# Optimization experiments

Hardware: AMD Instinct MI355X
Metric: run time of the kernel (lower is better)

Reference implementation:

```python
import math
import jax, jax.numpy as jnp
from jax import lax


D_MODEL = 2048
BATCH = 4
SEQ = 4096
DEPTH = 4

GRID_W = 64
CTX_LEN = 256
BRANCH_WIDTH = D_MODEL // 2
N_BRANCH = 3
A_DH = 64
A_DV = 2 * A_DH
A_HEADS = BRANCH_WIDTH // A_DV
A_QK_WIDTH = A_HEADS * 2 * A_DH
A_SCALE = A_DH ** -0.5
A_Q_BLOCK = 128
ROPE_THETA = 10000.0
ROPE_PAIRS = A_DH // 4
LAMBDA_STD = 0.1
B_CHUNK = 128
B_GROUPS = 8
B_GDIM = BRANCH_WIDTH // B_GROUPS
C_WINDOWS = (2, 4, 8, 16)
C_GROUPS = len(C_WINDOWS)
C_GDIM = BRANCH_WIDTH // C_GROUPS
FFN_HIDDEN = ((8 * D_MODEL + 3 * 256 - 1) // (3 * 256)) * 256
ALPHA = (2 * DEPTH) ** 0.25
BETA = (8 * DEPTH) ** -0.25
LN_EPS = 1e-6
Q_OFF = 0
K_OFF = Q_OFF + A_QK_WIDTH
V_OFF = K_OFF + A_QK_WIDTH
V_END = V_OFF + BRANCH_WIDTH
BU_OFF = V_END
C_OFF = BU_OFF + 2 * BRANCH_WIDTH
G_OFF = C_OFF + BRANCH_WIDTH
IN_WIDTH = G_OFF + N_BRANCH * D_MODEL


f32 = jnp.float32


def norm_only(x):
    xf = x.astype(f32)
    mu = jnp.mean(xf, -1, keepdims=True)
    var = jnp.mean(jnp.square(xf - mu), -1, keepdims=True)
    return ((xf - mu) * lax.rsqrt(var + LN_EPS)).astype(x.dtype)


def layer_norm(x, g, b):
    xf = x.astype(f32)
    mu = jnp.mean(xf, -1, keepdims=True)
    var = jnp.mean(jnp.square(xf - mu), -1, keepdims=True)
    return ((xf - mu) * lax.rsqrt(var + LN_EPS) * g + b).astype(x.dtype)


def rms_norm(x, g):
    xf = x.astype(f32)
    return (xf * lax.rsqrt(jnp.mean(jnp.square(xf), -1, keepdims=True) + LN_EPS) * g).astype(x.dtype)


def adaln(cond, w, b, n_chunks):
    width = n_chunks * D_MODEL
    return jax.nn.silu(cond) @ w[:, :width] + b[:width]


def axial_rope_tables(row, col):
    inv = ROPE_THETA ** (-jnp.arange(ROPE_PAIRS, dtype=f32) / ROPE_PAIRS)
    ang = jnp.stack([row.astype(f32)[:, None] * inv, col.astype(f32)[:, None] * inv], axis=1)
    return jnp.cos(ang), jnp.sin(ang)


def apply_rope(x, cos, sin):
    xr = x.reshape(x.shape[:-1] + (2, 2, ROPE_PAIRS)).astype(f32)
    x1, x2 = xr[..., 0, :], xr[..., 1, :]
    cb, sb = cos[:, None, None], sin[:, None, None]
    out = jnp.stack([x1 * cb - x2 * sb, x1 * sb + x2 * cb], axis=-2)
    return out.reshape(x.shape).astype(x.dtype)


def heads_qk(z):
    return z.reshape(z.shape[0], z.shape[1], A_HEADS, 2, A_DH)


def heads_v(z):
    return z.reshape(z.shape[0], z.shape[1], A_HEADS, A_DV)


def diff_attention(q, k, v, lam):
    s = jnp.einsum('bqhmd,bkhmd->bhmqk', q, k).astype(f32) * A_SCALE
    p = jax.nn.softmax(s, axis=-1)
    a = (p[:, :, 0] - lam * p[:, :, 1]).astype(v.dtype)
    return jnp.einsum('bhqk,bkhd->bqhd', a, v)


def latent_diff_attention(q, k, v, lam):
    bsz, n, h, m, d = q.shape
    nblk = n // A_Q_BLOCK
    qb = jnp.moveaxis(q.reshape(bsz, nblk, A_Q_BLOCK, h, m, d), 1, 0)
    ob = lax.map(lambda blk: diff_attention(blk, k, v, lam), qb)
    return jnp.moveaxis(ob, 0, 1).reshape(bsz, n, h, v.shape[-1])


def diff_post(o, g, lam_init):
    o = rms_norm(o, g) * (1.0 - lam_init)
    return o.reshape(o.shape[0], o.shape[1], BRANCH_WIDTH)


def gmlp_branch(z_uv, ln_g, ln_b, w_s, b_s):
    z = jax.nn.gelu(z_uv, approximate=False)
    u, v = z[..., :BRANCH_WIDTH], z[..., BRANCH_WIDTH:]
    v = layer_norm(v, ln_g, ln_b)
    bsz, n, _ = v.shape
    v = v.reshape(bsz, n // B_CHUNK, B_CHUNK, B_GROUPS, B_GDIM)
    s = jnp.einsum('gij,bnjgc->bnigc', w_s, v) + b_s.T[:, :, None]
    return u * s.reshape(bsz, n, BRANCH_WIDTH)


def pool_branch(z, w_pool, scale):
    bsz, n, _ = z.shape
    zf = z.reshape(bsz, n, C_GROUPS, C_GDIM).astype(f32)
    cs = jnp.concatenate([jnp.zeros_like(zf[:, :1]), jnp.cumsum(zf, axis=1)], axis=1)
    t = jnp.arange(n)
    pooled = []
    for g, w in enumerate(C_WINDOWS):
        lo = jnp.clip(t - w // 2, 0, n)
        hi = jnp.clip(t - w // 2 + w, 0, n)
        cs_g = cs[:, :, g]
        pooled.append((cs_g[:, hi] - cs_g[:, lo]) / (hi - lo).astype(f32)[None, :, None])
    d = (jnp.stack(pooled, axis=2) - zf).astype(z.dtype)
    y = jnp.einsum('blgc,gcd->blgd', d, w_pool)
    return y.reshape(bsz, n, BRANCH_WIDTH) * scale


def merge_branches(z_gate, y_a, y_b, y_c, w_branch, w_out):
    bsz, n, _ = z_gate.shape
    ys = jnp.stack([y_a, y_b, y_c], axis=2)
    proj = jnp.einsum('blnw,nwd->blnd', ys, w_branch)
    gates = jax.nn.sigmoid(z_gate.reshape(bsz, n, N_BRANCH, D_MODEL))
    return jnp.sum(gates * proj, axis=2) @ w_out


def swiglu(h, w_gu, w_down):
    z = h @ w_gu
    return (jax.nn.silu(z[..., :FFN_HIDDEN]) * z[..., FFN_HIDDEN:]) @ w_down


def setup_inputs(seed: int = 0) -> dict:
    key = jax.random.key(seed)
    ks = jax.random.split(key, 24)

    def nrm(k, shape, scale):
        return jax.random.normal(k, shape, f32) * scale

    return {
        'x': nrm(ks[0], (BATCH, SEQ, D_MODEL), 1.0),
        'c': nrm(ks[1], (BATCH, D_MODEL), 1.0),
        'ctx': nrm(ks[2], (BATCH, CTX_LEN, D_MODEL), 1.0),
        'c_ctx': nrm(ks[3], (D_MODEL,), 1.0),
        'w_ada': nrm(ks[4], (DEPTH, D_MODEL, 6 * D_MODEL), 0.5 * D_MODEL ** -0.5),
        'b_ada': nrm(ks[5], (DEPTH, 6 * D_MODEL), 0.02),
        'w_in': nrm(ks[6], (DEPTH, D_MODEL, IN_WIDTH), D_MODEL ** -0.5),
        'lam_qk': nrm(ks[7], (DEPTH, 4, A_DH), LAMBDA_STD),
        'subln_g': 1.0 + nrm(ks[8], (DEPTH, A_DV), 0.1),
        'gmlp_ln_g': 1.0 + nrm(ks[9], (DEPTH, BRANCH_WIDTH), 0.1),
        'gmlp_ln_b': nrm(ks[10], (DEPTH, BRANCH_WIDTH), 0.02),
        'w_spatial': nrm(ks[11], (DEPTH, B_GROUPS, B_CHUNK, B_CHUNK), B_CHUNK ** -0.5),
        'b_spatial': 1.0 + nrm(ks[12], (DEPTH, B_GROUPS, B_CHUNK), 0.1),
        'w_pool': nrm(ks[13], (DEPTH, C_GROUPS, C_GDIM, C_GDIM), C_GDIM ** -0.5),
        'pool_scale': 1.0 + nrm(ks[14], (DEPTH, BRANCH_WIDTH), 0.1),
        'w_branch': nrm(ks[15], (DEPTH, N_BRANCH, BRANCH_WIDTH, D_MODEL), BRANCH_WIDTH ** -0.5),
        'w_out': nrm(ks[16], (DEPTH, D_MODEL, D_MODEL), BETA * D_MODEL ** -0.5),
        'ln1_g': 1.0 + nrm(ks[17], (DEPTH, D_MODEL), 0.1),
        'ln1_b': nrm(ks[18], (DEPTH, D_MODEL), 0.02),
        'w_gu': nrm(ks[19], (DEPTH, D_MODEL, 2 * FFN_HIDDEN), D_MODEL ** -0.5),
        'w_down': nrm(ks[20], (DEPTH, FFN_HIDDEN, D_MODEL), BETA * FFN_HIDDEN ** -0.5),
        'ln2_g': 1.0 + nrm(ks[21], (DEPTH, D_MODEL), 0.1),
        'ln2_b': nrm(ks[22], (DEPTH, D_MODEL), 0.02),
    }


def reference(x, c, ctx, c_ctx, w_ada, b_ada, w_in, lam_qk, subln_g, gmlp_ln_g, gmlp_ln_b,
              w_spatial, b_spatial, w_pool, pool_scale, w_branch, w_out, ln1_g, ln1_b,
              w_gu, w_down, ln2_g, ln2_b):
    n_lat = x.shape[1]
    rows = n_lat // GRID_W
    row = jnp.repeat(jnp.arange(rows), GRID_W)
    col = jnp.tile(jnp.arange(GRID_W), rows)
    cos, sin = axial_rope_tables(row, col)

    x = norm_only(x)
    ctx = norm_only(ctx)

    for l in range(DEPTH):
        last = l == DEPTH - 1
        lam_init = 0.8 - 0.6 * math.exp(-0.3 * l)
        lq = lam_qk[l].astype(f32)
        lam = jnp.exp(jnp.sum(lq[0] * lq[1])) - jnp.exp(jnp.sum(lq[2] * lq[3])) + lam_init

        sh_m, sc_m, g_m, sh_f, sc_f, g_f = jnp.split(adaln(c, w_ada[l], b_ada[l], 6)[:, None, :], 6, axis=-1)
        n_ctx_mod = 2 if last else 6
        mods_c = jnp.split(adaln(c_ctx, w_ada[l], b_ada[l], n_ctx_mod), n_ctx_mod, axis=-1)

        h = x * (1.0 + sc_m) + sh_m
        hc = ctx * (1.0 + mods_c[1]) + mods_c[0]
        z = h @ w_in[l]
        if last:
            zc_kv = hc @ w_in[l][:, K_OFF:V_END]
        else:
            zc = hc @ w_in[l]
            zc_kv = zc[..., K_OFF:V_END]
        k_c = heads_qk(zc_kv[..., :A_QK_WIDTH])
        v_c = heads_v(zc_kv[..., A_QK_WIDTH:])

        q = apply_rope(heads_qk(z[..., Q_OFF:K_OFF]), cos, sin)
        k = apply_rope(heads_qk(z[..., K_OFF:V_OFF]), cos, sin)
        v = heads_v(z[..., V_OFF:V_END])
        k_all = jnp.concatenate([k_c, k], axis=1)
        v_all = jnp.concatenate([v_c, v], axis=1)
        y_a = diff_post(latent_diff_attention(q, k_all, v_all, lam), subln_g[l], lam_init)
        y_b = gmlp_branch(z[..., BU_OFF:C_OFF], gmlp_ln_g[l], gmlp_ln_b[l], w_spatial[l], b_spatial[l])
        y_c = pool_branch(z[..., C_OFF:G_OFF], w_pool[l], pool_scale[l])
        out = merge_branches(z[..., G_OFF:], y_a, y_b, y_c, w_branch[l], w_out[l])
        x = layer_norm(ALPHA * x + g_m * out, ln1_g[l], ln1_b[l])

        hf = x * (1.0 + sc_f) + sh_f
        x = layer_norm(ALPHA * x + g_f * swiglu(hf, w_gu[l], w_down[l]), ln2_g[l], ln2_b[l])

        if not last:
            _, _, g_mc, sh_fc, sc_fc, g_fc = mods_c
            q_c = heads_qk(zc[..., Q_OFF:K_OFF])
            y_ac = diff_post(diff_attention(q_c, k_c, v_c, lam), subln_g[l], lam_init)
            y_bc = gmlp_branch(zc[..., BU_OFF:C_OFF], gmlp_ln_g[l], gmlp_ln_b[l], w_spatial[l], b_spatial[l])
            y_cc = pool_branch(zc[..., C_OFF:G_OFF], w_pool[l], pool_scale[l])
            out_c = merge_branches(zc[..., G_OFF:], y_ac, y_bc, y_cc, w_branch[l], w_out[l])
            ctx = layer_norm(ALPHA * ctx + g_mc * out_c, ln1_g[l], ln1_b[l])
            hfc = ctx * (1.0 + sc_fc) + sh_fc
            ctx = layer_norm(ALPHA * ctx + g_fc * swiglu(hfc, w_gu[l], w_down[l]), ln2_g[l], ln2_b[l])

    return x
```

## Files before the change

kernel.hip:

```cpp
#include <hip/hip_runtime.h>
#include <cstdio>
#include <cstdint>
#include <cmath>
namespace pg8 {
#define PG8_LAS __attribute__((address_space(3)))
typedef unsigned short bf16_t;
typedef short bf16x8 __attribute__((ext_vector_type(8)));
typedef float f32x4 __attribute__((ext_vector_type(4)));
typedef unsigned u32x4 __attribute__((ext_vector_type(4)));
constexpr int BM = 256, BK = 64, HALF = 128, HTB = HALF * BK * 2  , STAGE_BYTES = 8 * HTB, NXCD = 8, WGM = 4;

__host__ __device__ __forceinline__ int lds_byte(int r, int c) { const int st = (r >> 4) * 2 + (c >> 5), rr = r & 15, cc = c & 31, ob = rr * 64 + cc * 2; return st * 1024 + (ob ^ (((ob >> 9) & 1) << 5)); }
__host__ __device__ __forceinline__ void stage_rc(int b, int& R, int& C) { const int st = b / 1024, sb = b % 1024, swz = sb ^ (((sb >> 9) & 1) << 5); R = (st >> 1) * 16 + swz / 64; C = (st & 1) * 32 + (swz % 64) / 2; }
__host__ __device__ __forceinline__ int perm32(int rho) { const int n = rho >> 4, i = rho & 15; return 8 * (i >> 2) + 4 * n + (i & 3); }

struct Unit { int pm, pn, ka; };
struct Gemm { const bf16_t* A; const bf16_t* Bt; int M, N, K, lda, ldb; };

struct StaticOrder {
    int nM, nN, nwg, G, c, wgm;
    __host__ __device__ void init(int M, int N, int G_, int c_, int wgm_ = WGM) { nM = M / BM; nN = N / BM; nwg = nM * nN; G = G_; c = c_; wgm = wgm_; }
    __host__ __device__ bool next(int i, Unit& u) const {
        const long L = (long)i * G + c; if (L >= nwg) return false;
        int wgid = (int)L; { const int q = nwg / NXCD, r = nwg % NXCD, xcd = wgid % NXCD, off = wgid / NXCD; wgid = (xcd < r ? xcd * (q + 1) : r * (q + 1) + (xcd - r) * q) + off; }
// ... 575 lines not shown
    }
    __syncthreads();
}
__device__ __forceinline__ void cvt_layer(Frame& F, int l, int gw, int NGW) {
    LAS float* scr = (LAS float*)(F.lds + __builtin_amdgcn_readfirstlane(F.ltid() >> 6) * 16384);
    for (int it = gw; it < CV_LAYER; it += NGW) cvt_dispatch(F, l * CV_LAYER + it, scr);
}
__device__ __forceinline__ void mods_reduce_layer(Frame& F, int l) {
    const int gt = F.vcu * NWAVES * 64 + F.ltid(), NGT = F.G * NWAVES * 64;
    for (int i = gt; i < 5 * (INW / 4); i += NGT) { const int g = i / (INW / 4), j = (i - g * (INW / 4)) * 4;
        f32x4 sm = *(const f32x4*)(F.b_ada + (size_t)l * INW + j);
#pragma unroll
        for (int ks = 0; ks < 16; ++ks) sm += *(const f32x4*)(F.modp + (((size_t)ks * 4 + l) * 5 + g) * INW + j);
        *(f32x4*)(F.mods + ((size_t)l * 5 + g) * INW + j) = sm; }
}
__device__ __forceinline__ void phase_a1(Frame& F) {
    const int gw = F.vcu * NWAVES + __builtin_amdgcn_readfirstlane(F.ltid() >> 6), NGW = F.G * NWAVES;
#pragma nounroll
    for (int l = 0; l < (TAILWORK ? 1 : DEPTH); ++l) ada_partial_layer(F, l, gw, NGW);
#pragma nounroll
    for (int l = 0; l < (TAILWORK ? 1 : DEPTH); ++l) cvt_layer(F, l, gw, NGW);
    for (int it = gw; it < (DEPTH * 8 * 128 * 128) / 512; it += NGW) { const size_t e = (size_t)it * 512 + (F.ltid() & 63) * 8;
        const f32x4 a = *(const f32x4*)(F.w_sp + e), b = *(const f32x4*)(F.w_sp + e + 4);
        v4u o; o.x = pk2(a[0], a[1]); o.y = pk2(a[2], a[3]); o.z = pk2(b[0], b[1]); o.w = pk2(b[2], b[3]); *(v4u*)(F.Wsp + e) = o; }
    if (gw == 0) {
        for (int e = (F.ltid() & 63); e < 1024; e += 64) { const int pos = e >> 4, pr = e & 15;
            const double ang = (double)pos * rope_inv(pr); const double twopi = 6.283185307179586476925286766559;
            const double kq = __builtin_rint(ang / twopi); const double rr = ang - kq * twopi; const double r2 = rr * rr;
            double sn = 1.0, cs = 1.0;
#pragma unroll
            for (int n = 14; n >= 1; --n) { sn = 1.0 - sn * r2 / (double)((2 * n) * (2 * n + 1)); cs = 1.0 - cs * r2 / (double)((2 * n - 1) * (2 * n)); }
            sn *= rr;
            F.rope[2 * e] = (float)cs; F.rope[2 * e + 1] = (float)sn; }
    }
}
__device__ __forceinline__ void phase_a2(Frame& F) {
#pragma nounroll
    for (int l = 0; l < (TAILWORK ? 1 : DEPTH); ++l) mods_reduce_layer(F, l); }
__device__ __forceinline__ void ln_row(const float* src, const bf16* tadd, const float* part, int npart, const float* gam, const float* bet, float* xo, float xs, bf16* ho, const float* sc, const float* sh, int lane) {
    f32x4 v[8]; float s = 0.f;
#pragma unroll
    for (int j = 0; j < 8; ++j) v[j] = __builtin_nontemporal_load((const GAS f32x4*)(src + 4 * lane + 256 * j));
    if (tadd) {
#pragma unroll
        for (int j = 0; j < 8; ++j) { const v2u t2 = *(const GAS v2u*)(tadd + 4 * lane + 256 * j); v[j] += (f32x4){bflo(t2.x), bfhi(t2.x), bflo(t2.y), bfhi(t2.y)}; } }
    for (int p = 0; p < npart; ++p) {
#pragma unroll
        for (int j = 0; j < 8; ++j) v[j] += __builtin_nontemporal_load((const GAS f32x4*)(part + (size_t)p * 1024 * D + 4 * lane + 256 * j)); }
#pragma unroll
    for (int j = 0; j < 8; ++j) s += (v[j][0] + v[j][1]) + (v[j][2] + v[j][3]);
    const float mean = wave_sum(s) * (1.f / D); float s2 = 0.f;
#pragma unroll
    for (int j = 0; j < 8; ++j) { v[j] = v[j] - mean; s2 += (v[j][0] * v[j][0] + v[j][1] * v[j][1]) + (v[j][2] * v[j][2] + v[j][3] * v[j][3]); }
    const float rstd = 1.0f / sqrtf(wave_sum(s2) * (1.f / D) + LN_EPS);
#pragma unroll
    for (int j = 0; j < 8; ++j) { const int col = 4 * lane + 256 * j; f32x4 xn = v[j] * rstd;
        if (gam) xn = xn * *(const f32x4*)(gam + col) + *(const f32x4*)(bet + col);
        if (xo) __builtin_nontemporal_store(xn * xs, (GAS f32x4*)(xo + col));
        if (ho) { const f32x4 hv = xn * (1.0f + *(const f32x4*)(sc + col)) + *(const f32x4*)(sh + col); v2u o; o.x = pk2(hv[0], hv[1]); o.y = pk2(hv[2], hv[3]); __builtin_nontemporal_store(o, (GAS v2u*)(ho + col)); } }
}
__device__ __forceinline__ int row_group(int row) { return row < MLAT ? (row >> 12) : 4; }
__device__ __forceinline__ void phase_a3(Frame& F) {
    const int gw = F.vcu * NWAVES + __builtin_amdgcn_readfirstlane(F.ltid() >> 6), NGW = F.G * NWAVES;
    for (int row = gw; row < MTOT; row += NGW) { const float* src = row < MLAT ? F.x + (size_t)row * D : F.ctx + (size_t)(row - MLAT) * D; const float* md = F.mods + (size_t)row_group(row) * INW;
        ln_row(src, nullptr, nullptr, 0, nullptr, nullptr, F.X + (size_t)row * D, ALPHA, F.HA + (size_t)row * D, md + D, md, (F.ltid() & 63)); }
}
#ifndef LN_NT
#define LN_NT 1
#endif
#if LN_NT
#define LN_LD(p) __builtin_nontemporal_load(p)
#define LN_ST(p, v) __builtin_nontemporal_store((v), (p))
#else
#define LN_LD(p) (*(p))
#define LN_ST(p, v) (*(p) = (v))
#endif
__device__ __forceinline__ void ln_finish(f32x4 (&v)[8], const float* gam, const float* bet, float* xo, float xs, bf16* ho, const float* sc, const float* sh, int lane) {
    float s = 0.f;
#pragma unroll
    for (int j = 0; j < 8; ++j) s += (v[j][0] + v[j][1]) + (v[j][2] + v[j][3]);
    const float mean = wave_sum(s) * (1.f / D); float s2 = 0.f;
#pragma unroll
    for (int j = 0; j < 8; ++j) { v[j] = v[j] - mean; s2 += (v[j][0] * v[j][0] + v[j][1] * v[j][1]) + (v[j][2] * v[j][2] + v[j][3] * v[j][3]); }
    const float rstd = 1.0f / sqrtf(wave_sum(s2) * (1.f / D) + LN_EPS);
#pragma unroll
    for (int j = 0; j < 8; ++j) { const int col = 4 * lane + 256 * j; f32x4 xn = v[j] * rstd;
        xn = xn * *(const f32x4*)(gam + col) + *(const f32x4*)(bet + col);
        if (xo) LN_ST((GAS f32x4*)(xo + col), xn * xs);
        if (ho) { const f32x4 hv = xn * (1.0f + *(const f32x4*)(sc + col)) + *(const f32x4*)(sh + col); v2u o; o.x = pk2(hv[0], hv[1]); o.y = pk2(hv[2], hv[3]); LN_ST((GAS v2u*)(ho + col), o); } }
}
__device__ __forceinline__ void phase_ln(Frame& F, const float* gam, const float* bet, int nrows, bool to_out, bool want_h, int lm, int moff, int nsplit, bool dry = false) {
    const int gw = F.vcu * NWAVES + __builtin_amdgcn_readfirstlane(F.ltid() >> 6), NGW = F.G * NWAVES; const int lane = F.ltid() & 63;
    f32x4 xa[8]; v2u ta[8];
    int row = gw;
    if (row < MLAT) {
#pragma unroll
        for (int j = 0; j < 8; ++j) { xa[j] = LN_LD((const GAS f32x4*)(F.X + (size_t)row * D + 4 * lane + 256 * j)); ta[j] = LN_LD((const GAS v2u*)(F.Y + (size_t)row * D + 4 * lane + 256 * j)); } }
    for (; row < MLAT; row += NGW) {
        f32x4 v[8];
#pragma unroll
        for (int j = 0; j < 8; ++j) v[j] = xa[j] + (f32x4){bflo(ta[j].x), bfhi(ta[j].x), bflo(ta[j].y), bfhi(ta[j].y)};
        const int nx = row + NGW;
        if (nx < MLAT) {
#pragma unroll
            for (int j = 0; j < 8; ++j) { xa[j] = LN_LD((const GAS f32x4*)(F.X + (size_t)nx * D + 4 * lane + 256 * j)); ta[j] = LN_LD((const GAS v2u*)(F.Y + (size_t)nx * D + 4 * lane + 256 * j)); } }
        const float* md = F.mods + ((size_t)lm * 5 + (row >> 12)) * INW + moff;
        ln_finish(v, gam, bet, dry ? (float*)(F.Z + (size_t)134 * MiB) + (size_t)row * D : (to_out ? F.out + (size_t)row * D : F.X + (size_t)row * D), to_out ? 1.0f : ALPHA, want_h ? (dry ? F.MG : F.HA) + (size_t)row * D : nullptr, md + D, md, lane);
    }
    for (; row < nrows; row += NGW) { const float* md = F.mods + ((size_t)lm * 5 + 4) * INW + moff;
        ln_row(F.X + (size_t)row * D, nullptr, (const float*)(F.Z + (size_t)100 * MiB) + (size_t)(row - MLAT) * D, nsplit, gam, bet, dry ? (float*)(F.Z + (size_t)134 * MiB) + (size_t)row * D : (to_out ? F.out + (size_t)row * D : F.X + (size_t)row * D), to_out ? 1.0f : ALPHA, want_h ? (dry ? F.MG : F.HA) + (size_t)row * D : nullptr, md + D, md, lane); }
}

constexpr int AT_KB = 0, AT_VB = 32768, AT_TILE = 16384, AT_XB = 65536;
__device__ __forceinline__ s16x4 vtr(const LAS unsigned char* p) { typedef short v4i16_t __attribute__((ext_vector_type(4))); return __builtin_bit_cast(s16x4, __builtin_amdgcn_ds_read_tr16_b64_v4i16((LAS v4i16_t*)p)); }
__device__ __forceinline__ float max3f(float a, float b, float c) { float r; asm("v_max3_f32 %0, %1, %2, %3" : "=v"(r) : "v"(a), "v"(b), "v"(c)); return r; }
__device__ __forceinline__ float max2f(float a, float b) { float r; asm("v_max_f32_e32 %0, %1, %2" : "=v"(r) : "v"(a), "v"(b)); return r; }
__device__ __forceinline__ void glds16(const void* gsrc, unsigned lds_dst) { unsigned keep;
    asm volatile("s_mov_b32 %0, m0\n\ts_mov_b32 m0, %2\n\ts_nop 0\n\tglobal_load_lds_dwordx4 %1, off\n\ts_mov_b32 m0, %0" : "=&s"(keep) : "v"(gsrc), "s"(lds_dst) : "memory"); }
#ifndef XTRA_EXP
#define XTRA_EXP 0
#endif
#define AT_WAITV(n) asm volatile("s_waitcnt vmcnt(" #n ")" ::: "memory")
#define AT_BAR() asm volatile("s_waitcnt lgkmcnt(0)\n\ts_barrier" ::: "memory")
__device__ __forceinline__ void attn_unit(Frame& F, int b, int h, int qb, bool ctxq, float lam, float oscale, const float* subg) {
    int lane_ = (F.ltid() & 63); asm volatile("" : "+v"(lane_));
    const int lane = lane_, wid = __builtin_amdgcn_readfirstlane(F.ltid() >> 6), r32 = lane & 31, hi = lane >> 5, m = wid >> 2, qg = wid & 3; const bool lead = wid < 4;
    const bf16* Z = F.Z;
    const int qrow = (ctxq ? MLAT + b * CTXL : b * SEQ) + qb * 128 + qg * 32 + r32;
    bf16x8 qf[4];
#pragma unroll
    for (int d0 = 0; d0 < 4; ++d0) qf[d0] = *(const GAS bf16x8*)(Z + (size_t)qrow * INW + Q_OFF + h * 128 + m * 64 + d0 * 16 + hi * 8);
    const int NT = ctxq ? 4 : 68;
    const bf16* Kbh = F.KB + (size_t)(b * 8 + h) * 4352 * 128; const bf16* Vbh = F.VB + (size_t)(b * 8 + h) * 4352 * 128;
    const unsigned lds0 = (unsigned)(size_t)F.lds;
    const int prow = 8 * wid + (lane >> 4), ppos = lane & 15;
    const unsigned koff0 = (unsigned)(prow * 128 + ((ppos ^ (prow & 15)) * 8)), koff1 = (unsigned)((prow + 4) * 128 + ((ppos ^ ((prow + 4) & 15)) * 8));
    const unsigned voff0 = (unsigned)(prow * 128 + ((ppos ^ (4 * (prow & 3))) * 8)), voff1 = voff0 + 4 * 128;
    const unsigned kdst = (unsigned)__builtin_amdgcn_readfirstlane((int)(lds0 + AT_KB + wid * 2048)), vdst = (unsigned)__builtin_amdgcn_readfirstlane((int)(lds0 + AT_VB + wid * 2048));
#define AT_DMAK(t, bufo) do { const bf16* tb_ = Kbh + (size_t)(t) * 8192; glds16(tb_ + koff0, kdst + (bufo)); glds16(tb_ + koff1, kdst + (bufo) + 1024); } while (0)
#define AT_DMAV(t, bufo) do { const bf16* tb_ = Vbh + (size_t)(t) * 8192; glds16(tb_ + voff0, vdst + (bufo)); glds16(tb_ + voff1, vdst + (bufo) + 1024); } while (0)
    f32x16 o[4];
#pragma unroll
    for (int db = 0; db < 4; ++db)
#pragma unroll
        for (int r = 0; r < 16; ++r) o[db][r] = 0.f;
    float mref = 0.f, lsum = 0.f;
    f32x16 negm;
#pragma unroll
    for (int r = 0; r < 16; ++r) negm[r] = 0.f;
    const unsigned kaddr0 = AT_KB + r32 * 256 + (((8 * m + hi) ^ (r32 & 15)) << 4);
    const int a4 = (lane & 15) >> 2, cc = 2 * ((lane >> 4) & 1) + ((lane & 3) >> 1);
    const unsigned vaddr0 = AT_VB + (4 * hi + a4) * 256 + ((4 * a4 + cc) << 4) + 8 * (lane & 1);
    __syncthreads();
    AT_DMAK(0, 0); AT_DMAV(0, 0);
    AT_WAITV(2); AT_BAR();
    if (!lead) { if (NT > 1) { AT_DMAK(1, AT_TILE); AT_WAITV(2); } else AT_WAITV(0); AT_BAR(); }
    for (int t = 0; t < NT; ++t) {
        const unsigned bo = (t & 1) ? AT_TILE : 0; const bool more = (t + 1 < NT);
        if (more) { if (lead) AT_DMAK(t + 1, bo ^ AT_TILE); else AT_DMAV(t + 1, bo ^ AT_TILE); }
        unsigned kb_ = kaddr0 + bo, vb_ = vaddr0 + bo; asm volatile("" : "+v"(kb_), "+v"(vb_));
        f32x16 p0, p1;
        { bf16x8 kf[4][2];
#pragma unroll
          for (int d0 = 0; d0 < 4; ++d0) { const unsigned ka = kb_ ^ (unsigned)((2 * d0) << 4); kf[d0][0] = *(const LAS bf16x8*)(F.lds + ka); kf[d0][1] = *(const LAS bf16x8*)(F.lds + ka + 32 * 256); }
          __builtin_amdgcn_sched_barrier(0);
          p0 = __builtin_amdgcn_mfma_f32_32x32x16_bf16(kf[0][0], qf[0], negm, 0, 0, 0);
#pragma unroll
          for (int d0 = 1; d0 < 4; ++d0) p0 = __builtin_amdgcn_mfma_f32_32x32x16_bf16(kf[d0][0], qf[d0], p0, 0, 0, 0);
          p1 = __builtin_amdgcn_mfma_f32_32x32x16_bf16(kf[0][1], qf[0], negm, 0, 0, 0);
#pragma unroll
          for (int d0 = 1; d0 < 4; ++d0) p1 = __builtin_amdgcn_mfma_f32_32x32x16_bf16(kf[d0][1], qf[d0], p1, 0, 0, 0); }
        { float tmax = max3f(p0[0], p1[0], p0[1]);
#pragma unroll
          for (int r = 1; r < 15; ++r) tmax = max3f(tmax, p1[r], p0[r + 1]);
          tmax = max2f(tmax, p1[15]); { auto rr_ = __builtin_amdgcn_permlane32_swap(__float_as_uint(tmax), __float_as_uint(tmax), false, false); tmax = max2f(__uint_as_float(rr_[0]), __uint_as_float(rr_[1])); }
          if (t == 0) { mref = tmax;
#pragma unroll
              for (int r = 0; r < 16; ++r) { p0[r] -= tmax; p1[r] -= tmax; negm[r] = -mref; }
          } else if (__any(tmax > 8.0f)) {
              const float dl = __builtin_fmaxf(tmax, 0.f); mref += dl; const float al = __builtin_amdgcn_exp2f(-dl); lsum *= al;
#pragma unroll
              for (int r = 0; r < 16; ++r) { p0[r] -= dl; p1[r] -= dl; negm[r] = -mref; }
#pragma unroll
              for (int db = 0; db < 4; ++db)
#pragma unroll
                  for (int r = 0; r < 16; ++r) o[db][r] *= al;
          } }
#define AT_SOFTMAX(P, PK) do { \
        if (XTRA_EXP) { float d0_ = P[0], d1_ = P[1], d2_ = P[2], d3_ = P[3]; _Pragma("unroll") for (int x_ = 0; x_ < XTRA_EXP / 4; ++x_) asm volatile("v_exp_f32 %0, %0\n\tv_exp_f32 %1, %1\n\tv_exp_f32 %2, %2\n\tv_exp_f32 %3, %3" : "+v"(d0_), "+v"(d1_), "+v"(d2_), "+v"(d3_)); } \
        float ls0_ = 0.f, ls1_ = 0.f, ls2_ = 0.f, ls3_ = 0.f; \
        _Pragma("unroll") for (int r = 0; r < 16; r += 4) { P[r] = __builtin_amdgcn_exp2f(P[r]); P[r + 1] = __builtin_amdgcn_exp2f(P[r + 1]); P[r + 2] = __builtin_amdgcn_exp2f(P[r + 2]); P[r + 3] = __builtin_amdgcn_exp2f(P[r + 3]); \
            ls0_ += P[r]; ls1_ += P[r + 1]; ls2_ += P[r + 2]; ls3_ += P[r + 3]; } \
        lsum += (ls0_ + ls1_) + (ls2_ + ls3_); \
        _Pragma("unroll") for (int s_ = 0; s_ < 2; ++s_) { v4u w_; \
            w_.x = cvtpk(P[8 * s_ + 0], P[8 * s_ + 1]); w_.y = cvtpk(P[8 * s_ + 2], P[8 * s_ + 3]); w_.z = cvtpk(P[8 * s_ + 4], P[8 * s_ + 5]); w_.w = cvtpk(P[8 * s_ + 6], P[8 * s_ + 7]); \
            PK[s_] = __builtin_bit_cast(bf16x8, w_); } } while (0)
        bf16x8 pka[2], pkb[2];
        AT_SOFTMAX(p0, pka);
        if (more) AT_WAITV(2); else AT_WAITV(0);
        AT_BAR();
        if (lead) { if (more) AT_DMAV(t + 1, bo ^ AT_TILE); } else { if (t + 2 < NT) AT_DMAK(t + 2, bo); }
        { s16x4 va_[4][2][2], vc_[4][2][2];
#define AT_VLOAD(dst, kh_) do { _Pragma("unroll") for (int d_ = 0; d_ < 4; ++d_) { const unsigned va = vb_ ^ (unsigned)(d_ << 6); \
            _Pragma("unroll") for (int s_ = 0; s_ < 2; ++s_) { dst[d_][s_][0] = vtr(F.lds + va + (32 * (kh_) + 16 * s_) * 256); dst[d_][s_][1] = vtr(F.lds + va + (32 * (kh_) + 16 * s_ + 8) * 256); } } } while (0)
#define AT_VMMA(src, PK) do { _Pragma("unroll") for (int s_ = 0; s_ < 2; ++s_) _Pragma("unroll") for (int d_ = 0; d_ < 4; ++d_) { \
            const bf16x8 vf = (bf16x8){src[d_][s_][0][0], src[d_][s_][0][1], src[d_][s_][0][2], src[d_][s_][0][3], src[d_][s_][1][0], src[d_][s_][1][1], src[d_][s_][1][2], src[d_][s_][1][3]}; \
            o[d_] = __builtin_amdgcn_mfma_f32_32x32x16_bf16(vf, PK[s_], o[d_], 0, 0, 0); } } while (0)
          AT_VLOAD(va_, 0); __builtin_amdgcn_sched_barrier(0);
          AT_VLOAD(vc_, 1); __builtin_amdgcn_sched_barrier(0);
          AT_VMMA(va_, pka);
          AT_SOFTMAX(p1, pkb);
          AT_VMMA(vc_, pkb);
          __builtin_amdgcn_sched_barrier(0);
#undef AT_VLOAD
#undef AT_VMMA
        }
#undef AT_SOFTMAX
        if (lead) { if (more) AT_WAITV(2); } else { if (t + 2 < NT) AT_WAITV(2); else AT_WAITV(0); }
        AT_BAR();
    }
    if (lead) AT_BAR();
    const float lt = lsum + __shfl_xor(lsum, 32);
    LAS float* xs = (LAS float*)(F.lds + AT_XB) + qg * 4096 + lane;
    if (!lead) { const float sc1 = lam / lt;
#pragma unroll
        for (int db = 0; db < 4; ++db)
#pragma unroll
            for (int r = 0; r < 16; ++r) xs[(db * 16 + r) * 64] = o[db][r] * sc1; }
    __syncthreads();
    if (lead) {
        const float i0 = 1.0f / lt; float ss = 0.f;
#pragma unroll
        for (int db = 0; db < 4; ++db)
#pragma unroll
            for (int r = 0; r < 16; ++r) { const float v = o[db][r] * i0 - xs[(db * 16 + r) * 64]; o[db][r] = v; ss += v * v; }
        ss += __shfl_xor(ss, 32);
        const float rs = oscale / sqrtf(ss * (1.0f / 128.0f) + LN_EPS);
        bf16* yp = F.Y + (size_t)qrow * YW + h * 128 + 4 * hi;
#pragma unroll
        for (int db = 0; db < 4; ++db)
#pragma unroll
            for (int g4 = 0; g4 < 4; ++g4) { const int d = 32 * db + 8 * g4; const f32x4 gv = *(const f32x4*)(subg + d + 4 * hi);
                v2u w; w.x = cvtpk(o[db][4 * g4 + 0] * rs * gv[0], o[db][4 * g4 + 1] * rs * gv[1]); w.y = cvtpk(o[db][4 * g4 + 2] * rs * gv[2], o[db][4 * g4 + 3] * rs * gv[3]);
                *(GAS v2u*)(yp + d) = w; }
    }
#undef AT_DMAK
#undef AT_DMAV
}

constexpr int GM_ST = 0, GM_VT = 1024, GM_VP = 272;
__device__ __forceinline__ void gmlp_unit(Frame& F, int row0, int l) {
    int tid_ = F.ltid(); asm volatile("" : "+v"(tid_)); const int tid = tid_, lane = tid & 63, wid = __builtin_amdgcn_readfirstlane(F.ltid() >> 6);
    typedef float f32x2v __attribute__((ext_vector_type(2)));
    LAS f32x2v* st = (LAS f32x2v*)(F.lds + GM_ST); LAS unsigned char* vt = F.lds + GM_VT;
    const bf16* Z = F.Z;
    __syncthreads();
#pragma unroll
    for (int hb = 0; hb < 2; ++hb) {
        v4u va[8], vb[8];
#pragma unroll
        for (int i = 0; i < 8; ++i) { const bf16* vp = Z + (size_t)(row0 + wid * 16 + hb * 8 + i) * INW + BU_OFF + BW + lane * 16; va[i] = *(const GAS v4u*)(vp); vb[i] = *(const GAS v4u*)(vp + 8); }
#pragma unroll
        for (int i = 0; i < 8; ++i) { const v4u a = va[i], b2 = vb[i];
            const float x[16] = {bflo(a.x), bfhi(a.x), bflo(a.y), bfhi(a.y), bflo(a.z), bfhi(a.z), bflo(a.w), bfhi(a.w), bflo(b2.x), bfhi(b2.x), bflo(b2.y), bfhi(b2.y), bflo(b2.z), bfhi(b2.z), bflo(b2.w), bfhi(b2.w)};
            float s = 0.f;
#pragma unroll
            for (int e = 0; e < 16; ++e) s += x[e];
            const float mean = wave_sum(s) * (1.0f / 1024.0f); float q = 0.f;
#pragma unroll
            for (int e = 0; e < 16; ++e) { const float dd = x[e] - mean; q += dd * dd; }
            const float rstd = 1.0f / sqrtf(wave_sum(q) * (1.0f / 1024.0f) + LN_EPS);
            if (lane == 0) st[wid * 16 + hb * 8 + i] = (f32x2v){mean, rstd}; }
    }
    const float* lng = F.gln_g + (size_t)l * BW; const float* lnb = F.gln_b + (size_t)l * BW;
    const int j = tid & 127, cc = tid >> 7;
    const int fr = lane & 15, fq = lane >> 4, tok = wid * 16 + fr;
    const bf16* vsrc = Z + (size_t)(row0 + j) * INW + BU_OFF + BW + cc * 32;
    v4u vr[4];
#pragma unroll
    for (int q4 = 0; q4 < 4; ++q4) vr[q4] = *(const GAS v4u*)(vsrc + q4 * 8);
    __syncthreads();
    const f32x2v sj = st[j];
#pragma unroll 1
    for (int g = 0; g < 8; ++g) {
        bf16x8 wf[4]; v2u uu[8];
        const bf16* wg = F.Wsp + ((size_t)l * 8 + g) * 16384 + (size_t)tok * 128 + fq * 8;
#pragma unroll
        for (int ks = 0; ks < 4; ++ks) wf[ks] = *(const GAS bf16x8*)(wg + ks * 32);
        const bf16* up = Z + (size_t)(row0 + tok) * INW + BU_OFF + g * 128 + 4 * fq;
#pragma unroll
        for (int ct = 0; ct < 8; ++ct) uu[ct] = *(const GAS v2u*)(up + ct * 16);
        const float bias = F.b_sp[((size_t)l * 8 + g) * 128 + tok];
#pragma unroll
        for (int q4 = 0; q4 < 4; ++q4) { const v4u a = vr[q4]; const int c0 = cc * 32 + q4 * 8;
            const f32x4 g0 = *(const f32x4*)(lng + g * 128 + c0), g1 = *(const f32x4*)(lng + g * 128 + c0 + 4), b0 = *(const f32x4*)(lnb + g * 128 + c0), b1 = *(const f32x4*)(lnb + g * 128 + c0 + 4);
            const float xv[8] = {bflo(a.x), bfhi(a.x), bflo(a.y), bfhi(a.y), bflo(a.z), bfhi(a.z), bflo(a.w), bfhi(a.w)};
#pragma unroll
            for (int e = 0; e < 8; ++e) { const float gg = e < 4 ? g0[e & 3] : g1[e & 3], bb = e < 4 ? b0[e & 3] : b1[e & 3]; const float y = (xv[e] - sj.x) * sj.y * gg + bb;
                *(LAS bf16*)(vt + (c0 + e) * GM_VP + j * 2) = (bf16)f2bf(y); } }
        if (g < 7) {
#pragma unroll
            for (int q4 = 0; q4 < 4; ++q4) vr[q4] = *(const GAS v4u*)(vsrc + (g + 1) * 128 + q4 * 8);
        }
        __syncthreads();
#pragma unroll
        for (int ct = 0; ct < 8; ++ct) { f32x4 acc = {0.f, 0.f, 0.f, 0.f};
#pragma unroll
            for (int ks = 0; ks < 4; ++ks) { const bf16x8 af = *(const LAS bf16x8*)(vt + (ct * 16 + fr) * GM_VP + (ks * 32 + fq * 8) * 2); acc = __builtin_amdgcn_mfma_f32_16x16x32_bf16(af, wf[ks], acc, 0, 0, 0); }
            const v2u u2 = uu[ct];
            v2u w; w.x = cvtpk(bflo(u2.x) * (acc[0] + bias), bfhi(u2.x) * (acc[1] + bias)); w.y = cvtpk(bflo(u2.y) * (acc[2] + bias), bfhi(u2.y) * (acc[3] + bias));
            *(GAS v2u*)(F.Y + (size_t)(row0 + tok) * YW + BW + g * 128 + ct * 16 + 4 * fq) = w; }
        __syncthreads();
    }
}

constexpr int PL_DP = 528;
template <int GI> __device__ __forceinline__ void pool_unit(Frame& F, int row0, int l) {
    int tid_ = F.ltid(); asm volatile("" : "+v"(tid_)); const int tid = tid_, lane = tid & 63, wid = __builtin_amdgcn_readfirstlane(F.ltid() >> 6);
    LAS unsigned char* dt = F.lds;
    const bf16* Z = F.Z;
    constexpr int W = 2 << GI, HW = W / 2, NR = 8 + W - 1;
    const int seqlen = row0 < MLAT ? SEQ : CTXL; const int s0 = row0 < MLAT ? (row0 & ~(SEQ - 1)) : MLAT + ((row0 - MLAT) & ~(CTXL - 1));
    const int fr = lane & 15, fq = lane >> 4;
    bf16x8 wa[8][2];
    { const bf16* wp = F.Wpool + ((size_t)l * 4 + GI) * 65536 + (size_t)(wid * 32 + fr) * 256 + fq * 8;
#pragma unroll
      for (int ks = 0; ks < 8; ++ks) { wa[ks][0] = *(const GAS bf16x8*)(wp + ks * 32); wa[ks][1] = *(const GAS bf16x8*)(wp + 16 * 256 + ks * 32); } }
    __syncthreads();
    { const int ch = tid & 31, tg = tid >> 5;
      const bf16* zc = Z + C_OFF + GI * 256 + ch * 8; const int p0 = row0 - s0 + tg * 8;
      v4u rw[NR];
#pragma unroll
      for (int k = 0; k < NR; ++k) { const int q = p0 - HW + k; const bool ok = (q >= 0) && (q < seqlen); const int qq = ok ? q : p0; const v4u a = *(const GAS v4u*)(zc + (size_t)(s0 + qq) * INW); rw[k] = ok ? a : (v4u){0u, 0u, 0u, 0u}; }
      float sum[8] = {0.f, 0.f, 0.f, 0.f, 0.f, 0.f, 0.f, 0.f};
#pragma unroll
      for (int k = 0; k < W; ++k) { const v4u a = rw[k]; sum[0] += bflo(a.x); sum[1] += bfhi(a.x); sum[2] += bflo(a.y); sum[3] += bfhi(a.y); sum[4] += bflo(a.z); sum[5] += bfhi(a.z); sum[6] += bflo(a.w); sum[7] += bfhi(a.w); }
#pragma unroll
      for (int i = 0; i < 8; ++i) { const int p = p0 + i; const int lo = p - HW < 0 ? 0 : p - HW; const int hi = p - HW + W > seqlen ? seqlen : p - HW + W; const float inv = 1.0f / (float)(hi - lo);
          const v4u zz = rw[i + HW];
          v4u o; o.x = pk2(sum[0] * inv - bflo(zz.x), sum[1] * inv - bfhi(zz.x)); o.y = pk2(sum[2] * inv - bflo(zz.y), sum[3] * inv - bfhi(zz.y));
          o.z = pk2(sum[4] * inv - bflo(zz.z), sum[5] * inv - bfhi(zz.z)); o.w = pk2(sum[6] * inv - bflo(zz.w), sum[7] * inv - bfhi(zz.w));
          *(LAS v4u*)(dt + (tg * 8 + i) * PL_DP + ch * 16) = o;
          if (i < 7) { const v4u a = rw[i + W], b = rw[i];
              sum[0] += bflo(a.x) - bflo(b.x); sum[1] += bfhi(a.x) - bfhi(b.x); sum[2] += bflo(a.y) - bflo(b.y); sum[3] += bfhi(a.y) - bfhi(b.y);
              sum[4] += bflo(a.z) - bflo(b.z); sum[5] += bfhi(a.z) - bfhi(b.z); sum[6] += bflo(a.w) - bflo(b.w); sum[7] += bfhi(a.w) - bfhi(b.w); } } }
    __syncthreads();
    { f32x4 acc[2][8];
#pragma unroll
      for (int a = 0; a < 2; ++a)
#pragma unroll
          for (int tt = 0; tt < 8; ++tt) acc[a][tt] = (f32x4){0.f, 0.f, 0.f, 0.f};
#pragma unroll
      for (int ks = 0; ks < 8; ++ks) {
#pragma unroll
          for (int tt = 0; tt < 8; ++tt) { const bf16x8 bfr = *(const LAS bf16x8*)(dt + (tt * 16 + fr) * PL_DP + (ks * 32 + fq * 8) * 2);
              acc[0][tt] = __builtin_amdgcn_mfma_f32_16x16x32_bf16(wa[ks][0], bfr, acc[0][tt], 0, 0, 0); acc[1][tt] = __builtin_amdgcn_mfma_f32_16x16x32_bf16(wa[ks][1], bfr, acc[1][tt], 0, 0, 0); } }
      const float* ps = F.pool_scale + (size_t)l * BW + GI * 256;
#pragma unroll
      for (int a = 0; a < 2; ++a) { const int dd = wid * 32 + a * 16 + 4 * fq; const f32x4 sc = *(const f32x4*)(ps + dd);
#pragma unroll
          for (int tt = 0; tt < 8; ++tt) { const f32x4 v = acc[a][tt] * sc; v2u wv; wv.x = cvtpk(v[0], v[1]); wv.y = cvtpk(v[2], v[3]);
              *(GAS v2u*)(F.Y + (size_t)(row0 + tt * 16 + fr) * YW + 2 * BW + GI * 256 + dd) = wv; } } }
}
__device__ __forceinline__ void pool_dispatch(Frame& F, int row0, int g, int l) {
    if (g == 0) pool_unit<0>(F, row0, l); else if (g == 1) pool_unit<1>(F, row0, l); else if (g == 2) pool_unit<2>(F, row0, l); else pool_unit<3>(F, row0, l);
}

#ifndef MIXM
#define MIXM 7
#endif
__device__ __forceinline__ void phase_mixers(Frame& F, int l, float lam_init) {
    const bool last = (l == DEPTH - 1);
    float d01 = 0.f, d23 = 0.f; const float* lq = F.lam_qk + (size_t)l * 256;
    for (int i = 0; i < 64; ++i) { d01 += lq[i] * lq[64 + i]; d23 += lq[128 + i] * lq[192 + i]; }
// ... 180 lines not shown
```

Baseline: 12.01 ms.

## Software-pipeline diff-attention loop to overlap QK^T of next tile with PV

Restructures the attention inner loop into a two-stage software pipeline. The QK^T MFMAs for tile t are interleaved with the exp, row-sum and bf16 packing of tile t-1's scores. The PV MFMAs for tile t-1 are interleaved with the exp of tile t's scores, and any running-max rescale of the output is deferred until after the PV. K and V DMA double buffering is reorganised so both go out each step, replacing the earlier lead/non-lead split of DMA issue. Explicit prologue and epilogue stages are added. The aim is to hide exp/VALU latency and LDS reads behind matrix-core work, at the cost of more live registers (V fragments and two score accumulator sets) and tighter, hand-placed scheduling barriers.

New measurement: 11.66 ms. -2.9%, faster.

```diff
diff --git a/kernel.hip b/kernel.hip
--- a/kernel.hip
+++ b/kernel.hip
@@ -751,74 +751,90 @@
     const int a4 = (lane & 15) >> 2, cc = 2 * ((lane >> 4) & 1) + ((lane & 3) >> 1);
     const unsigned vaddr0 = AT_VB + (4 * hi + a4) * 256 + ((4 * a4 + cc) << 4) + 8 * (lane & 1);
     __syncthreads();
-    AT_DMAK(0, 0); AT_DMAV(0, 0);
-    AT_WAITV(2); AT_BAR();
-    if (!lead) { if (NT > 1) { AT_DMAK(1, AT_TILE); AT_WAITV(2); } else AT_WAITV(0); AT_BAR(); }
-    for (int t = 0; t < NT; ++t) {
-        const unsigned bo = (t & 1) ? AT_TILE : 0; const bool more = (t + 1 < NT);
-        if (more) { if (lead) AT_DMAK(t + 1, bo ^ AT_TILE); else AT_DMAV(t + 1, bo ^ AT_TILE); }
-        unsigned kb_ = kaddr0 + bo, vb_ = vaddr0 + bo; asm volatile("" : "+v"(kb_), "+v"(vb_));
-        f32x16 p0, p1;
-        { bf16x8 kf[4][2];
-#pragma unroll
-          for (int d0 = 0; d0 < 4; ++d0) { const unsigned ka = kb_ ^ (unsigned)((2 * d0) << 4); kf[d0][0] = *(const LAS bf16x8*)(F.lds + ka); kf[d0][1] = *(const LAS bf16x8*)(F.lds + ka + 32 * 256); }
-          __builtin_amdgcn_sched_barrier(0);
-          p0 = __builtin_amdgcn_mfma_f32_32x32x16_bf16(kf[0][0], qf[0], negm, 0, 0, 0);
-#pragma unroll
-          for (int d0 = 1; d0 < 4; ++d0) p0 = __builtin_amdgcn_mfma_f32_32x32x16_bf16(kf[d0][0], qf[d0], p0, 0, 0, 0);
-          p1 = __builtin_amdgcn_mfma_f32_32x32x16_bf16(kf[0][1], qf[0], negm, 0, 0, 0);
-#pragma unroll
-          for (int d0 = 1; d0 < 4; ++d0) p1 = __builtin_amdgcn_mfma_f32_32x32x16_bf16(kf[d0][1], qf[d0], p1, 0, 0, 0); }
-        { float tmax = max3f(p0[0], p1[0], p0[1]);
-#pragma unroll
-          for (int r = 1; r < 15; ++r) tmax = max3f(tmax, p1[r], p0[r + 1]);
-          tmax = max2f(tmax, p1[15]); { auto rr_ = __builtin_amdgcn_permlane32_swap(__float_as_uint(tmax), __float_as_uint(tmax), false, false); tmax = max2f(__uint_as_float(rr_[0]), __uint_as_float(rr_[1])); }
-          if (t == 0) { mref = tmax;
-#pragma unroll
-              for (int r = 0; r < 16; ++r) { p0[r] -= tmax; p1[r] -= tmax; negm[r] = -mref; }
-          } else if (__any(tmax > 8.0f)) {
-              const float dl = __builtin_fmaxf(tmax, 0.f); mref += dl; const float al = __builtin_amdgcn_exp2f(-dl); lsum *= al;
-#pragma unroll
-              for (int r = 0; r < 16; ++r) { p0[r] -= dl; p1[r] -= dl; negm[r] = -mref; }
-#pragma unroll
-              for (int db = 0; db < 4; ++db)
-#pragma unroll
-                  for (int r = 0; r < 16; ++r) o[db][r] *= al;
-          } }
-#define AT_SOFTMAX(P, PK) do { \
-        if (XTRA_EXP) { float d0_ = P[0], d1_ = P[1], d2_ = P[2], d3_ = P[3]; _Pragma("unroll") for (int x_ = 0; x_ < XTRA_EXP / 4; ++x_) asm volatile("v_exp_f32 %0, %0\n\tv_exp_f32 %1, %1\n\tv_exp_f32 %2, %2\n\tv_exp_f32 %3, %3" : "+v"(d0_), "+v"(d1_), "+v"(d2_), "+v"(d3_)); } \
-        float ls0_ = 0.f, ls1_ = 0.f, ls2_ = 0.f, ls3_ = 0.f; \
-        _Pragma("unroll") for (int r = 0; r < 16; r += 4) { P[r] = __builtin_amdgcn_exp2f(P[r]); P[r + 1] = __builtin_amdgcn_exp2f(P[r + 1]); P[r + 2] = __builtin_amdgcn_exp2f(P[r + 2]); P[r + 3] = __builtin_amdgcn_exp2f(P[r + 3]); \
-            ls0_ += P[r]; ls1_ += P[r + 1]; ls2_ += P[r + 2]; ls3_ += P[r + 3]; } \
-        lsum += (ls0_ + ls1_) + (ls2_ + ls3_); \
-        _Pragma("unroll") for (int s_ = 0; s_ < 2; ++s_) { v4u w_; \
-            w_.x = cvtpk(P[8 * s_ + 0], P[8 * s_ + 1]); w_.y = cvtpk(P[8 * s_ + 2], P[8 * s_ + 3]); w_.z = cvtpk(P[8 * s_ + 4], P[8 * s_ + 5]); w_.w = cvtpk(P[8 * s_ + 6], P[8 * s_ + 7]); \
-            PK[s_] = __builtin_bit_cast(bf16x8, w_); } } while (0)
-        bf16x8 pka[2], pkb[2];
-        AT_SOFTMAX(p0, pka);
-        if (more) AT_WAITV(2); else AT_WAITV(0);
-        AT_BAR();
-        if (lead) { if (more) AT_DMAV(t + 1, bo ^ AT_TILE); } else { if (t + 2 < NT) AT_DMAK(t + 2, bo); }
-        { s16x4 va_[4][2][2], vc_[4][2][2];
-#define AT_VLOAD(dst, kh_) do { _Pragma("unroll") for (int d_ = 0; d_ < 4; ++d_) { const unsigned va = vb_ ^ (unsigned)(d_ << 6); \
-            _Pragma("unroll") for (int s_ = 0; s_ < 2; ++s_) { dst[d_][s_][0] = vtr(F.lds + va + (32 * (kh_) + 16 * s_) * 256); dst[d_][s_][1] = vtr(F.lds + va + (32 * (kh_) + 16 * s_ + 8) * 256); } } } while (0)
-#define AT_VMMA(src, PK) do { _Pragma("unroll") for (int s_ = 0; s_ < 2; ++s_) _Pragma("unroll") for (int d_ = 0; d_ < 4; ++d_) { \
-            const bf16x8 vf = (bf16x8){src[d_][s_][0][0], src[d_][s_][0][1], src[d_][s_][0][2], src[d_][s_][0][3], src[d_][s_][1][0], src[d_][s_][1][1], src[d_][s_][1][2], src[d_][s_][1][3]}; \
-            o[d_] = __builtin_amdgcn_mfma_f32_32x32x16_bf16(vf, PK[s_], o[d_], 0, 0, 0); } } while (0)
-          AT_VLOAD(va_, 0); __builtin_amdgcn_sched_barrier(0);
-          AT_VLOAD(vc_, 1); __builtin_amdgcn_sched_barrier(0);
-          AT_VMMA(va_, pka);
-          AT_SOFTMAX(p1, pkb);
-          AT_VMMA(vc_, pkb);
-          __builtin_amdgcn_sched_barrier(0);
-#undef AT_VLOAD
-#undef AT_VMMA
-        }
-#undef AT_SOFTMAX
-        if (lead) { if (more) AT_WAITV(2); } else { if (t + 2 < NT) AT_WAITV(2); else AT_WAITV(0); }
-        AT_BAR();
-    }
-    if (lead) AT_BAR();
+#define AT_SB() __builtin_amdgcn_sched_barrier(0)
+#define AT_PIN(x) asm volatile("" : "+v"(x))
+#define AT_KFRAG(i) (*(const LAS bf16x8*)(F.lds + (kb_ ^ (unsigned)((2 * ((i) >> 1)) << 4)) + ((i) & 1) * 8192))
+#define AT_VFRAG(lo, hh, ks, db) do { const unsigned va_ = (vb_ ^ (unsigned)((db) << 6)) + (16 * (ks)) * 256; lo = vtr(F.lds + va_); hh = vtr(F.lds + va_ + 8 * 256); } while (0)
+#define AT_VF(lo, hh) ((bf16x8){lo[0], lo[1], lo[2], lo[3], hh[0], hh[1], hh[2], hh[3]})
+#define AT_MAXDEC(C0, C1, FIRST) do { \
+        float tmax = max3f(C0[0], C1[0], C0[1]); \
+        _Pragma("unroll") for (int r = 1; r < 15; ++r) tmax = max3f(tmax, C1[r], C0[r + 1]); \
+        tmax = max2f(tmax, C1[15]); { auto rr_ = __builtin_amdgcn_permlane32_swap(__float_as_uint(tmax), __float_as_uint(tmax), false, false); tmax = max2f(__uint_as_float(rr_[0]), __uint_as_float(rr_[1])); } \
+        resc = false; \
+        if (FIRST) { mref = tmax; \
+            _Pragma("unroll") for (int r = 0; r < 16; ++r) { C0[r] -= tmax; C1[r] -= tmax; negm[r] = -mref; } \
+        } else if (__any(tmax > 8.0f)) { \
+            const float dl = __builtin_fmaxf(tmax, 0.f); mref += dl; alr = __builtin_amdgcn_exp2f(-dl); lsum *= alr; resc = true; \
+            _Pragma("unroll") for (int r = 0; r < 16; ++r) { C0[r] -= dl; C1[r] -= dl; negm[r] = -mref; } \
+        } } while (0)
+#define AT_GAPA(i, CD, CS, PP, PB, PW, PWI) do { \
+        AT_VFRAG(vlo[i], vhi[i], (i) >> 2, (i) & 3); \
+        CD = __builtin_amdgcn_mfma_f32_32x32x16_bf16(((i) & 1) ? kfb : kfa, qf[(i) >> 1], CS, 0, 0, 0); \
+        if ((i) + 2 < 8) { if ((i) & 1) kfb = AT_KFRAG((i) + 2); else kfa = AT_KFRAG((i) + 2); } \
+        sacc += PP[PB]; sacc += PP[PB + 1]; sacc += PP[PB + 2]; sacc += PP[PB + 3]; AT_PIN(sacc); \
+        PW[PWI] = cvtpk(PP[PB], PP[PB + 1]); PW[PWI + 1] = cvtpk(PP[PB + 2], PP[PB + 3]); AT_PIN(PW); AT_SB(); } while (0)
+#define AT_GAPB(j, VL, VH, PW, CC, CB) do { \
+        if ((j) < 8) AT_VFRAG(wlo[j], whi[j], 2 + ((j) >> 2), (j) & 3); \
+        o[(j) & 3] = __builtin_amdgcn_mfma_f32_32x32x16_bf16(AT_VF(VL, VH), __builtin_bit_cast(bf16x8, PW), o[(j) & 3], 0, 0, 0); \
+        CC[CB] = __builtin_amdgcn_exp2f(CC[CB]); CC[CB + 1] = __builtin_amdgcn_exp2f(CC[CB + 1]); AT_PIN(CC); AT_SB(); } while (0)
+#define AT_STEP(C0, C1, P0, P1, T) do { \
+        const unsigned kbo_ = ((T) & 1) ? AT_TILE : 0, vbo_ = ((T) & 1) ? 0 : AT_TILE; \
+        if ((T) + 1 < NT) AT_DMAK((T) + 1, kbo_ ^ AT_TILE); \
+        AT_DMAV((T), vbo_ ^ AT_TILE); \
+        unsigned kb_ = kaddr0 + kbo_, vb_ = vaddr0 + vbo_; asm volatile("" : "+v"(kb_), "+v"(vb_)); \
+        bf16x8 kfa = AT_KFRAG(0), kfb = AT_KFRAG(1); float sacc = 0.f; AT_SB(); \
+        AT_GAPA(0, C0, negm, P0, 0, pw0, 0); AT_GAPA(1, C1, negm, P0, 4, pw0, 2); AT_GAPA(2, C0, C0, P0, 8, pw1, 0); AT_GAPA(3, C1, C1, P0, 12, pw1, 2); \
+        AT_GAPA(4, C0, C0, P1, 0, pw2, 0); AT_GAPA(5, C1, C1, P1, 4, pw2, 2); AT_GAPA(6, C0, C0, P1, 8, pw3, 0); AT_GAPA(7, C1, C1, P1, 12, pw3, 2); \
+        lsum += sacc; \
+        AT_MAXDEC(C0, C1, false); AT_SB(); \
+        AT_GAPB(0, vlo[0], vhi[0], pw0, C0, 0); AT_GAPB(1, vlo[1], vhi[1], pw0, C0, 2); AT_GAPB(2, vlo[2], vhi[2], pw0, C0, 4); AT_GAPB(3, vlo[3], vhi[3], pw0, C0, 6); \
+        AT_GAPB(4, vlo[4], vhi[4], pw1, C0, 8); AT_GAPB(5, vlo[5], vhi[5], pw1, C0, 10); AT_GAPB(6, vlo[6], vhi[6], pw1, C0, 12); AT_GAPB(7, vlo[7], vhi[7], pw1, C0, 14); \
+        AT_GAPB(8, wlo[0], whi[0], pw2, C1, 0); AT_GAPB(9, wlo[1], whi[1], pw2, C1, 2); AT_GAPB(10, wlo[2], whi[2], pw2, C1, 4); AT_GAPB(11, wlo[3], whi[3], pw2, C1, 6); \
+        AT_GAPB(12, wlo[4], whi[4], pw3, C1, 8); AT_GAPB(13, wlo[5], whi[5], pw3, C1, 10); AT_GAPB(14, wlo[6], whi[6], pw3, C1, 12); AT_GAPB(15, wlo[7], whi[7], pw3, C1, 14); \
+        if (resc) { _Pragma("unroll") for (int db = 0; db < 4; ++db) _Pragma("unroll") for (int r = 0; r < 16; ++r) o[db][r] *= alr; } \
+        asm volatile("s_waitcnt vmcnt(0) lgkmcnt(0)\n\ts_barrier" ::: "memory"); } while (0)
+    f32x16 pA0, pA1, pB0, pB1; v4u pw0, pw1, pw2, pw3; s16x4 vlo[8], vhi[8], wlo[8], whi[8]; bool resc = false; float alr = 1.f;
+#pragma unroll
+    for (int r = 0; r < 16; ++r) { pB0[r] = 0.f; pB1[r] = 0.f; }
+    pw0 = pw1 = pw2 = pw3 = (v4u){0u, 0u, 0u, 0u};
+    AT_DMAK(0, 0);
+    asm volatile("s_waitcnt vmcnt(0) lgkmcnt(0)\n\ts_barrier" ::: "memory");
+    { if (NT > 1) AT_DMAK(1, AT_TILE);
+      AT_DMAV(0, 0);
+      unsigned kb_ = kaddr0; asm volatile("" : "+v"(kb_));
+      pA0 = __builtin_amdgcn_mfma_f32_32x32x16_bf16(AT_KFRAG(0), qf[0], negm, 0, 0, 0); pA1 = __builtin_amdgcn_mfma_f32_32x32x16_bf16(AT_KFRAG(1), qf[0], negm, 0, 0, 0);
+#pragma unroll
+      for (int d0 = 1; d0 < 4; ++d0) { pA0 = __builtin_amdgcn_mfma_f32_32x32x16_bf16(AT_KFRAG(2 * d0), qf[d0], pA0, 0, 0, 0); pA1 = __builtin_amdgcn_mfma_f32_32x32x16_bf16(AT_KFRAG(2 * d0 + 1), qf[d0], pA1, 0, 0, 0); }
+      AT_MAXDEC(pA0, pA1, true);
+#pragma unroll
+      for (int r = 0; r < 16; ++r) { pA0[r] = __builtin_amdgcn_exp2f(pA0[r]); pA1[r] = __builtin_amdgcn_exp2f(pA1[r]); }
+      asm volatile("s_waitcnt vmcnt(0) lgkmcnt(0)\n\ts_barrier" ::: "memory"); }
+    for (int t = 1; t < NT - 1; t += 2) { AT_STEP(pB0, pB1, pA0, pA1, t); AT_STEP(pA0, pA1, pB0, pB1, t + 1); }
+    AT_STEP(pB0, pB1, pA0, pA1, NT - 1);
+    { float sacc = 0.f;
+#pragma unroll
+      for (int r = 0; r < 16; ++r) sacc += pB0[r] + pB1[r];
+      lsum += sacc;
+      pw0 = (v4u){cvtpk(pB0[0], pB0[1]), cvtpk(pB0[2], pB0[3]), cvtpk(pB0[4], pB0[5]), cvtpk(pB0[6], pB0[7])}; pw1 = (v4u){cvtpk(pB0[8], pB0[9]), cvtpk(pB0[10], pB0[11]), cvtpk(pB0[12], pB0[13]), cvtpk(pB0[14], pB0[15])};
+      pw2 = (v4u){cvtpk(pB1[0], pB1[1]), cvtpk(pB1[2], pB1[3]), cvtpk(pB1[4], pB1[5]), cvtpk(pB1[6], pB1[7])}; pw3 = (v4u){cvtpk(pB1[8], pB1[9]), cvtpk(pB1[10], pB1[11]), cvtpk(pB1[12], pB1[13]), cvtpk(pB1[14], pB1[15])};
+      unsigned vb_ = vaddr0 + (((NT - 1) & 1) ? AT_TILE : 0); asm volatile("" : "+v"(vb_));
+#pragma unroll
+      for (int j = 0; j < 8; ++j) { AT_VFRAG(vlo[j], vhi[j], j >> 2, j & 3); AT_VFRAG(wlo[j], whi[j], 2 + (j >> 2), j & 3); }
+      AT_SB();
+#pragma unroll
+      for (int j = 0; j < 8; ++j) o[j & 3] = __builtin_amdgcn_mfma_f32_32x32x16_bf16(AT_VF(vlo[j], vhi[j]), __builtin_bit_cast(bf16x8, (j < 4) ? pw0 : pw1), o[j & 3], 0, 0, 0);
+#pragma unroll
+      for (int j = 0; j < 8; ++j) o[j & 3] = __builtin_amdgcn_mfma_f32_32x32x16_bf16(AT_VF(wlo[j], whi[j]), __builtin_bit_cast(bf16x8, (j < 4) ? pw2 : pw3), o[j & 3], 0, 0, 0);
+      asm volatile("s_waitcnt lgkmcnt(0)\n\ts_barrier" ::: "memory"); }
+#undef AT_SB
+#undef AT_PIN
+#undef AT_KFRAG
+#undef AT_VFRAG
+#undef AT_VF
+#undef AT_MAXDEC
+#undef AT_GAPA
+#undef AT_GAPB
+#undef AT_STEP
     const float lt = lsum + __shfl_xor(lsum, 32);
     LAS float* xs = (LAS float*)(F.lds + AT_XB) + qg * 4096 + lane;
     if (!lead) { const float sc1 = lam / lt;
```
